# Performance work log

Hardware: AMD Instinct MI355X
Metric: run time of the kernel (lower is better)

## Reference

```python
import math
import jax
import jax.numpy as jnp
from jax import lax

D_MODEL = 2048
BATCH = 4
SEQ = 4096
DEPTH = 4

GRID_W = 64
CTX_LEN = 256
N_MIXERS = 3
EXPAND = 2
D_INNER = EXPAND * D_MODEL
CONV_W = 3
DIFF_HEADS = D_INNER // 128
DIFF_HEAD_DIM = 64
DIFF_V_DIM = 2 * DIFF_HEAD_DIM
WIN_HEAD_DIM = 128
WIN_HEADS = D_INNER // WIN_HEAD_DIM
WIN_KV_HEADS = 8
WIN_GROUP = WIN_HEADS // WIN_KV_HEADS
WINDOW = 128
BLOCK = 128
ROPE_BASE = 10000.0
EPS = 1e-6
NEG_INF = -1e30


def rms_norm(t, g, eps=EPS):
    tf = t.astype(jnp.float32)
    y = tf * lax.rsqrt(jnp.mean(tf * tf, axis=-1, keepdims=True) + eps)
    return (y * g.astype(jnp.float32)).astype(t.dtype)


def modulation(cvec, w_mod, b_mod):
    m = jax.nn.silu(cvec) @ w_mod + b_mod
    return jnp.split(m, 3, axis=-1)


def axial_rope_tables(rows, head_dim, dtype):
    row = jnp.repeat(jnp.arange(rows), GRID_W).astype(jnp.float32)
    col = jnp.tile(jnp.arange(GRID_W), rows).astype(jnp.float32)
    n_freq = head_dim // 4
    inv_freq = ROPE_BASE ** (-(jnp.arange(n_freq, dtype=jnp.float32) / n_freq))
    ang = jnp.concatenate([row[:, None] * inv_freq, col[:, None] * inv_freq], axis=-1)
    return jnp.cos(ang).astype(dtype), jnp.sin(ang).astype(dtype)


def apply_axial_rope(t, cos, sin):
    d = t.shape[-1]
    q4 = d // 4
    tr = t.reshape(t.shape[:-1] + (2, 2, q4))
    t1, t2 = tr[..., 0, :], tr[..., 1, :]
    bshape = (cos.shape[0],) + (1,) * (t.ndim - 3) + (2, q4)
    cs, sn = cos.reshape(bshape), sin.reshape(bshape)
    return jnp.stack([t1 * cs - t2 * sn, t1 * sn + t2 * cs], axis=-2).reshape(t.shape)


def short_conv_branch(h, w_in, conv_w, conv_b, w_out):
    b_gate, c_gate, xt, z = jnp.split(h @ w_in, 4, axis=-1)
    u = c_gate * xt
    n = u.shape[1]
    half = CONV_W // 2
    up = jnp.pad(u, ((0, 0), (half, half), (0, 0)))
    y = sum(up[:, k:k + n] * conv_w[k] for k in range(CONV_W)) + conv_b
    return (b_gate * y * jax.nn.silu(z)) @ w_out


def short_conv_mixer(h, hc, params, need_ctx_out):
    w_in, conv_w, conv_b, w_out = params
    y = short_conv_branch(h, w_in, conv_w, conv_b, w_out)
    yc = short_conv_branch(hc, w_in, conv_w, conv_b, w_out) if need_ctx_out else None
    return y, yc


def _diff_heads(t, g, rope):
    B, L = t.shape[:2]
    t = rms_norm(t.reshape(B, L, DIFF_HEADS, 2, DIFF_HEAD_DIM), g).swapaxes(2, 3)
    if rope is not None:
        t = apply_axial_rope(t, *rope)
    return t


def diff_project(h, w_in, q_norm, k_norm, rope, kv_only):
    B, L, _ = h.shape
    if kv_only:
        k, v = jnp.split(h @ w_in[:, D_INNER:3 * D_INNER], 2, axis=-1)
        q = z = None
    else:
        q, k, v, z = jnp.split(h @ w_in, 4, axis=-1)
        q = _diff_heads(q, q_norm, rope)
    k = _diff_heads(k, k_norm, rope)
    v = v.reshape(B, L, DIFF_HEADS, DIFF_V_DIM)
    return q, k, v, z


def diff_attend(q, k, v, lam):
    s = jnp.einsum("bqmhd,bkmhd->bmhqk", q, k).astype(jnp.float32) * (DIFF_HEAD_DIM ** -0.5)
    p = jax.nn.softmax(s, axis=-1)
    w = p[:, 0] - lam * p[:, 1]
    return jnp.einsum("bhqk,bkhe->bqhe", w.astype(v.dtype), v)


def diff_finish(o, z, sub_norm, lam_init, w_out):
    B, L = o.shape[:2]
    o = rms_norm(o, sub_norm) * (1.0 - lam_init)
    return (o.reshape(B, L, D_INNER) * jax.nn.silu(z)) @ w_out


def diff_attention_mixer(h, hc, params, layer_idx, need_ctx_out, rope):
    w_in, q_norm, k_norm, lq1, lk1, lq2, lk2, sub_norm, w_out = params
    f32 = jnp.float32
    lam_init = 0.8 - 0.6 * math.exp(-0.3 * layer_idx)
    lam = (jnp.exp(jnp.sum(lq1.astype(f32) * lk1.astype(f32)))
           - jnp.exp(jnp.sum(lq2.astype(f32) * lk2.astype(f32))) + lam_init)
    B, L, _ = h.shape
    q, k, v, z = diff_project(h, w_in, q_norm, k_norm, rope, False)
    qc, kc, vc, zc = diff_project(hc, w_in, q_norm, k_norm, None, not need_ctx_out)
    k_all = jnp.concatenate([k, kc], axis=1)
    v_all = jnp.concatenate([v, vc], axis=1)

    def block(i):
        qb = lax.dynamic_slice_in_dim(q, i * BLOCK, BLOCK, axis=1)
        return diff_attend(qb, k_all, v_all, lam)

    o = lax.map(block, jnp.arange(L // BLOCK))
    o = jnp.moveaxis(o, 0, 1).reshape(B, L, DIFF_HEADS, DIFF_V_DIM)
    y = diff_finish(o, z, sub_norm, lam_init, w_out)
    yc = None
    if need_ctx_out:
        oc = diff_attend(qc, kc, vc, lam)
        yc = diff_finish(oc, zc, sub_norm, lam_init, w_out)
    return y, yc


def win_project(h, w_in, q_norm, k_norm, rope, kv_only):
    B, L, _ = h.shape
    kv_w = WIN_KV_HEADS * WIN_HEAD_DIM
    if kv_only:
        k, v = jnp.split(h @ w_in[:, D_INNER:D_INNER + 2 * kv_w], 2, axis=-1)
        q = z = None
    else:
        q, k, v, z = jnp.split(h @ w_in, [D_INNER, D_INNER + kv_w, D_INNER + 2 * kv_w], axis=-1)
        q = rms_norm(q.reshape(B, L, WIN_KV_HEADS, WIN_GROUP, WIN_HEAD_DIM), q_norm)
        if rope is not None:
            q = apply_axial_rope(q, *rope)
    k = rms_norm(k.reshape(B, L, WIN_KV_HEADS, WIN_HEAD_DIM), k_norm)
    if rope is not None:
        k = apply_axial_rope(k, *rope)
    v = v.reshape(B, L, WIN_KV_HEADS, WIN_HEAD_DIM)
    return q, k, v, z


def window_gqa_mixer(h, hc, params, need_ctx_out, rope):
    w_in, q_norm, k_norm, sink, w_out = params
    f32 = jnp.float32
    B, L, _ = h.shape
    scale = WIN_HEAD_DIM ** -0.5
    q, k, v, z = win_project(h, w_in, q_norm, k_norm, rope, False)
    qc, kc, vc, zc = win_project(hc, w_in, q_norm, k_norm, None, not need_ctx_out)
    n_ctx = kc.shape[1]
    sink_logit = sink.astype(f32).reshape(WIN_KV_HEADS, WIN_GROUP, 1, 1)
    pad = ((0, 0), (BLOCK, BLOCK), (0, 0), (0, 0))
    kp, vp = jnp.pad(k, pad), jnp.pad(v, pad)
    band = 3 * BLOCK
    offset = jnp.arange(BLOCK)[:, None] + BLOCK - jnp.arange(band)[None, :]
    in_window = jnp.abs(offset) <= WINDOW

    def block(i):
        qb = lax.dynamic_slice_in_dim(q, i * BLOCK, BLOCK, axis=1)
        kb = lax.dynamic_slice_in_dim(kp, i * BLOCK, band, axis=1)
        vb = lax.dynamic_slice_in_dim(vp, i * BLOCK, band, axis=1)
        kpos = i * BLOCK - BLOCK + jnp.arange(band)
        valid = in_window & ((kpos >= 0) & (kpos < L))[None, :]
        s_band = jnp.einsum("bqngd,bknd->bngqk", qb, kb).astype(f32) * scale
        s_band = jnp.where(valid, s_band, NEG_INF)
        s_ctx = jnp.einsum("bqngd,bknd->bngqk", qb, kc).astype(f32) * scale
        s_sink = jnp.broadcast_to(sink_logit, s_band.shape[:-1] + (1,))
        p = jax.nn.softmax(jnp.concatenate([s_band, s_ctx, s_sink], axis=-1), axis=-1)
        p_band = p[..., :band].astype(v.dtype)
        p_ctx = p[..., band:band + n_ctx].astype(v.dtype)
        return (jnp.einsum("bngqk,bknd->bqngd", p_band, vb)
                + jnp.einsum("bngqk,bknd->bqngd", p_ctx, vc))

    o = lax.map(block, jnp.arange(L // BLOCK))
    o = jnp.moveaxis(o, 0, 1).reshape(B, L, D_INNER)
    y = (o * jax.nn.silu(z)) @ w_out
    yc = None
    if need_ctx_out:
        s = jnp.einsum("bqngd,bknd->bngqk", qc, kc).astype(f32) * scale
        s_sink = jnp.broadcast_to(sink_logit, s.shape[:-1] + (1,))
        p = jax.nn.softmax(jnp.concatenate([s, s_sink], axis=-1), axis=-1)[..., :n_ctx]
        oc = jnp.einsum("bngqk,bknd->bqngd", p.astype(vc.dtype), vc).reshape(B, n_ctx, D_INNER)
        yc = (oc * jax.nn.silu(zc)) @ w_out
    return y, yc


def setup_inputs(seed: int = 0) -> dict:
    key = jax.random.key(seed)
    keys = iter(jax.random.split(key, 64))

    def rnd(shape, scale):
        return jax.random.normal(next(keys), shape, dtype=jnp.float32) * scale

    d_scale = D_MODEL ** -0.5
    e_scale = D_INNER ** -0.5
    kv_w = WIN_KV_HEADS * WIN_HEAD_DIM
    inp = {
        "x": rnd((BATCH, SEQ, D_MODEL), 1.0),
        "c": rnd((BATCH, D_MODEL), 1.0),
        "ctx": rnd((BATCH, CTX_LEN, D_MODEL), 1.0),
        "c_ctx": rnd((D_MODEL,), 1.0),
    }
    for i in range(DEPTH):
        p = f"l{i}_"
        kind = i % N_MIXERS
        inp[p + "norm"] = 1.0 + rnd((D_MODEL,), 0.05)
        inp[p + "w_mod"] = rnd((D_MODEL, 3 * D_MODEL), 0.5 * d_scale)
        inp[p + "b_mod"] = rnd((3 * D_MODEL,), 0.02)
        if kind == 0:
            inp[p + "w_in"] = rnd((D_MODEL, 4 * D_INNER), d_scale)
            inp[p + "conv_w"] = rnd((CONV_W, D_INNER), CONV_W ** -0.5)
            inp[p + "conv_b"] = rnd((D_INNER,), 0.02)
        elif kind == 1:
            inp[p + "w_in"] = rnd((D_MODEL, 4 * D_INNER), d_scale)
            inp[p + "q_norm"] = 1.0 + rnd((DIFF_HEAD_DIM,), 0.05)
            inp[p + "k_norm"] = 1.0 + rnd((DIFF_HEAD_DIM,), 0.05)
            inp[p + "lam_q1"] = rnd((DIFF_HEAD_DIM,), 0.1)
            inp[p + "lam_k1"] = rnd((DIFF_HEAD_DIM,), 0.1)
            inp[p + "lam_q2"] = rnd((DIFF_HEAD_DIM,), 0.1)
            inp[p + "lam_k2"] = rnd((DIFF_HEAD_DIM,), 0.1)
            inp[p + "sub_norm"] = 1.0 + rnd((DIFF_V_DIM,), 0.05)
        else:
            inp[p + "w_in"] = rnd((D_MODEL, 2 * D_INNER + 2 * kv_w), d_scale)
            inp[p + "q_norm"] = 1.0 + rnd((WIN_HEAD_DIM,), 0.05)
            inp[p + "k_norm"] = 1.0 + rnd((WIN_HEAD_DIM,), 0.05)
            inp[p + "sink"] = rnd((WIN_HEADS,), 1.0)
        inp[p + "w_out"] = rnd((D_INNER, D_MODEL), e_scale)
    return inp


def reference(x, c, ctx, c_ctx,
              l0_norm, l0_w_mod, l0_b_mod, l0_w_in, l0_conv_w, l0_conv_b, l0_w_out,
              l1_norm, l1_w_mod, l1_b_mod, l1_w_in, l1_q_norm, l1_k_norm,
              l1_lam_q1, l1_lam_k1, l1_lam_q2, l1_lam_k2, l1_sub_norm, l1_w_out,
              l2_norm, l2_w_mod, l2_b_mod, l2_w_in, l2_q_norm, l2_k_norm, l2_sink, l2_w_out,
              l3_norm, l3_w_mod, l3_b_mod, l3_w_in, l3_conv_w, l3_conv_b, l3_w_out):
# ... rest of the reference not shown
```

## Files before the change

kernel.hip:

```cpp
#include <hip/hip_runtime.h>
#include <hip/hip_cooperative_groups.h>
#include <cstdio>
#include <cstdint>
#define MK_SINGLE 1
namespace pg8 {
#define PG8_LAS __attribute__((address_space(3)))
typedef unsigned short bf16_t;
typedef short bf16x8 __attribute__((ext_vector_type(8)));
typedef float f32x4 __attribute__((ext_vector_type(4)));
typedef unsigned u32x4 __attribute__((ext_vector_type(4)));
constexpr int BM = 256, BK = 64, HALF = 128, HTB = HALF * BK * 2  , STAGE_BYTES = 8 * HTB, NXCD = 8, WGM = 8;

__host__ __device__ __forceinline__ int lds_byte(int r, int c) { const int st = (r >> 4) * 2 + (c >> 5), rr = r & 15, cc = c & 31, ob = rr * 64 + cc * 2; return st * 1024 + (ob ^ (((ob >> 9) & 1) << 5)); }
__host__ __device__ __forceinline__ void stage_rc(int b, int& R, int& C) { const int st = b / 1024, sb = b % 1024, swz = sb ^ (((sb >> 9) & 1) << 5); R = (st >> 1) * 16 + swz / 64; C = (st & 1) * 32 + (swz % 64) / 2; }
__host__ __device__ __forceinline__ int perm32(int rho) { const int n = rho >> 4, i = rho & 15; return 8 * (i >> 2) + 4 * n + (i & 3); }

struct Unit { int pm, pn, ko; };
struct Gemm { const bf16_t* A; const bf16_t* Bt; int M, N, K; int ld = 0; };

struct StaticOrder {
    int nM, nN, nwg, G, c;
    __host__ __device__ void init(int M, int N, int G_, int c_) { nM = M / BM; nN = N / BM; nwg = nM * nN; G = G_; c = c_; }
    __host__ __device__ bool next(int i, Unit& u) const {
        const long L = (long)i * G + c; if (L >= nwg) return false;
// ... 130 lines not shown
                for (int bj = 0; bj < 2; ++bj)
#pragma unroll
                    for (int n = 0; n < 2; ++n) { const f32x4 v = acc[ai][bj][m][n]; ss += (v[0] * v[0] + v[1] * v[1]) + (v[2] * v[2] + v[3] * v[3]); }
                ss += __shfl_xor(ss, 16); ss += __shfl_xor(ss, 32); ps[ai][m] = ss;
                if (fq == 0) xch[(ai * HALF + wr * 64 + m * 16 + fr) * 4 + wc] = ss; }
        asm volatile("s_waitcnt lgkmcnt(0)" ::: "memory"); __builtin_amdgcn_s_barrier(); asm volatile("" ::: "memory");
#pragma unroll
        for (int ai = 0; ai < 2; ++ai)
#pragma unroll
            for (int m = 0; m < 4; ++m) ps[ai][m] += xch[(ai * HALF + wr * 64 + m * 16 + fr) * 4 + (wc ^ 1)];
        const int ldo = isq ? 4096 : 1024;
        bf16_t* B = base + (isq ? (long)pn * BM : SLOT + (long)(pn - 16) * BM) + (size_t)(u.pm * BM + wr * 64 + fr) * ldo + 64 * wc + 16 * fq;
#pragma unroll
        for (int ai = 0; ai < 2; ++ai) {
            const int prow = (4 * u.pm + 2 * ai + wr) & 63;
#pragma unroll
            for (int m = 0; m < 4; ++m) {
                const int pos = w1 ? (16 * m + fr) : prow;
                const float rstd = 1.0f / sqrtf(ps[ai][m] * (1.0f / 128.0f) + 1e-6f);
                f32x4 y[2][2];
#pragma unroll
                for (int bj = 0; bj < 2; ++bj)
#pragma unroll
                    for (int n = 0; n < 2; ++n) y[bj][n] = acc[ai][bj][m][n] * rstd * gg[bj][n];
                if (latent) {
#pragma unroll
                    for (int n = 0; n < 2; ++n) { const float* tp = tab + (pos * 32 + 16 * n + 4 * fq) * 2;
                        const f32x4 A = *(const PG8_GAS f32x4*)tp, Bv = *(const PG8_GAS f32x4*)(tp + 4);
                        const f32x4 c = {A[0], A[2], Bv[0], Bv[2]}, sn = {A[1], A[3], Bv[1], Bv[3]};
                        const f32x4 t1 = y[0][n], t2 = y[1][n]; y[0][n] = t1 * c - t2 * sn; y[1][n] = t1 * sn + t2 * c; }
                }
                bf16_t* rowp = B + (size_t)((ai * HALF + m * 16) * ldo);
#pragma unroll
                for (int bj = 0; bj < 2; ++bj) { const f32x4 v0 = y[bj][0] * osc, v1 = y[bj][1] * osc;
                    u32x4 w; w.x = cvt_pk_bf16(v0[0], v0[1]); w.y = cvt_pk_bf16(v0[2], v0[3]); w.z = cvt_pk_bf16(v1[0], v1[1]); w.w = cvt_pk_bf16(v1[2], v1[3]);
                    *(PG8_GAS u32x4*)(rowp + 8 * bj) = w; }
            }
        }
    }
};
struct EpiConv {
    static constexpr bool PERM = false, AFTER_DRAIN = false;
    bf16_t* U; bf16_t* BZ;
    __device__ __forceinline__ void operator()(const f32x4 (&acc)[2][2][4][2], const Unit& u, int wr, int wc, int fr, int fq) const {
        const int row0 = u.pm * BM + wr * 64 + fr, col0 = u.pn * 64 + wc * 16 + 4 * fq;
#pragma unroll
        for (int ai = 0; ai < 2; ++ai)
#pragma unroll
            for (int m = 0; m < 4; ++m) { const size_t off = (size_t)(row0 + ai * HALF + m * 16) * 4096 + col0;
                const f32x4 bg = acc[ai][0][m][0], cg = acc[ai][0][m][1], xt = acc[ai][1][m][0], z = acc[ai][1][m][1];
                const f32x4 uu = cg * xt; f32x4 bz; bz[0] = bg[0] * silu_f(z[0]); bz[1] = bg[1] * silu_f(z[1]); bz[2] = bg[2] * silu_f(z[2]); bz[3] = bg[3] * silu_f(z[3]);
                u32x2 a; a.x = cvt_pk_bf16(uu[0], uu[1]); a.y = cvt_pk_bf16(uu[2], uu[3]); *(PG8_GAS u32x2*)(U + off) = a;
                u32x2 b; b.x = cvt_pk_bf16(bz[0], bz[1]); b.y = cvt_pk_bf16(bz[2], bz[3]); *(PG8_GAS u32x2*)(BZ + off) = b; }
    }
};
struct EpiResid {
    static constexpr bool PERM = false, AFTER_DRAIN = false;
    const float* xin; float* xout; const float* mod;
    __device__ __forceinline__ void operator()(const f32x4 (&acc)[2][2][4][2], const Unit& u, int wr, int wc, int fr, int fq) const {
        const float* src = xin + (size_t)u.pm * BM * 2048; float* dst = xout + (size_t)u.pm * BM * 2048;
        const float* gate = mod + (u.pm >> 4) * 6144 + 4096;
        const int rl = wr * 64 + fr, col0 = u.pn * BM + wc * 32 + 4 * fq;
        f32x4 gv[2][2];
#pragma unroll
        for (int bj = 0; bj < 2; ++bj)
#pragma unroll
            for (int n = 0; n < 2; ++n) gv[bj][n] = *(const PG8_GAS f32x4*)(gate + col0 + bj * HALF + n * 16);
#pragma unroll
        for (int ai = 0; ai < 2; ++ai)
#pragma unroll
            for (int mp = 0; mp < 2; ++mp) { f32x4 xs[2][2][2];
#pragma unroll
                for (int mm = 0; mm < 2; ++mm) { const size_t off = (size_t)(rl + ai * HALF + (2 * mp + mm) * 16) * 2048 + col0;
#pragma unroll
                    for (int bj = 0; bj < 2; ++bj)
#pragma unroll
                        for (int n = 0; n < 2; ++n) xs[mm][bj][n] = *(const PG8_GAS f32x4*)(src + off + bj * HALF + n * 16); }
#pragma unroll
                for (int mm = 0; mm < 2; ++mm) { const size_t off = (size_t)(rl + ai * HALF + (2 * mp + mm) * 16) * 2048 + col0;
#pragma unroll
                    for (int bj = 0; bj < 2; ++bj)
#pragma unroll
                        for (int n = 0; n < 2; ++n) *(PG8_GAS f32x4*)(dst + off + bj * HALF + n * 16) = xs[mm][bj][n] + gv[bj][n] * acc[ai][bj][2 * mp + mm][n]; }
                asm volatile("" ::: "memory"); }
    }
};
struct EpiSlab {
    static constexpr bool PERM = false, AFTER_DRAIN = false;
    float* slab;
    __device__ __forceinline__ void operator()(const f32x4 (&acc)[2][2][4][2], const Unit& u, int wr, int wc, int fr, int fq) const {
        float* dst = slab + ((size_t)(u.ko >> 9) * 1024 + (size_t)(u.pm - 64) * BM) * 2048;
        const int rl = wr * 64 + fr, col0 = u.pn * BM + wc * 32 + 4 * fq;
#pragma unroll
        for (int ai = 0; ai < 2; ++ai)
#pragma unroll
            for (int m = 0; m < 4; ++m) { const size_t off = (size_t)(rl + ai * HALF + m * 16) * 2048 + col0;
#pragma unroll
                for (int bj = 0; bj < 2; ++bj)
#pragma unroll
                    for (int n = 0; n < 2; ++n) *(PG8_GAS f32x4*)(dst + off + bj * HALF + n * 16) = acc[ai][bj][m][n]; }
    }
};
template <class Epi, class Sched, bool ALIGN_EPI = false, bool SP2 = false>
__device__ __forceinline__ void gemm_phase(PG8_LAS unsigned char* lds, const Gemm g, const Sched& S, const Epi& E) {
    int tid_ = threadIdx.x; asm volatile("" : "+v"(tid_));
    const int tid = tid_, wid = __builtin_amdgcn_readfirstlane(tid >> 6), lane = tid & 63, wr = wid >> 2, wc = wid & 3, fr = lane & 15, fq = lane >> 4;
// ... 91 lines not shown
#pragma unroll
            for (int b = 0; b < 2; ++b)
#pragma unroll
                for (int m = 0; m < 4; ++m)
#pragma unroll
                    for (int n = 0; n < 2; ++n) acc[a][b][m][n] = (f32x4){0.f, 0.f, 0.f, 0.f};
        cur = nxt; cA = nA; cB = nB; ++ui;
        if constexpr (ALIGN_EPI) { if (wr == 1) PG8_BAR; }
    }
    PG8_WAIT_V(0);
    if constexpr (!ALIGN_EPI) { if (wr == 0) PG8_BAR; }
    PG8_BAR;
    if constexpr (Epi::AFTER_DRAIN) { E.fused(acc, cur, wr, wc, fr, fq, lds, wid, lane); S.done(cur); }
#undef PG8_SA
#undef PG8_SB
#undef PG8_STAGE
#undef PG8_LDA
#undef PG8_LDB
#undef PG8_MMA
#undef PG8_WAIT_V
#undef PG8_WAIT_L
#undef PG8_BAR
#undef PG8_SCHED
}
}
namespace cg = cooperative_groups;
#define LAS __attribute__((address_space(3)))
#define GAS __attribute__((address_space(1)))
typedef unsigned short bf16;
typedef unsigned v4u __attribute__((ext_vector_type(4)));
typedef unsigned v2u __attribute__((ext_vector_type(2)));
typedef float f32x4 __attribute__((ext_vector_type(4)));
typedef float f32x16 __attribute__((ext_vector_type(16)));
typedef short bf16x8 __attribute__((ext_vector_type(8)));
typedef short s16x4 __attribute__((ext_vector_type(4)));
typedef float f32x2_t __attribute__((ext_vector_type(2)));
typedef __bf16 bf16x2_t __attribute__((ext_vector_type(2)));

constexpr int DM = 2048, DI = 4096, SEQ = 4096, ML = 16384, MC = 1024, MT = ML + MC;
constexpr float EPS = 1e-6f, LOG2E = 1.4426950408889634f;
constexpr float LAM_INIT1 = 0.35550906f;
constexpr int NWAVES = 8, NPH = 21;
constexpr int LDS_BYTES = 147456, LDS_BARST = LDS_BYTES - 64;

constexpr size_t MiB = 1u << 20;
constexpr size_t WS_MOD = 0, MOD_ZERO_BYTES = 512 * 1024;
constexpr size_t WS_BAR = 496 * 1024;
constexpr size_t WS_TAB = 1 * MiB;
constexpr size_t WS_WTIN = 2 * MiB, WS_WTOUT = 66 * MiB;
constexpr size_t WS_HA = 82 * MiB;
constexpr size_t WS_CBUF = 150 * MiB;
constexpr size_t WS_SLOT = 160 * MiB, SLOT_BYTES = 136 * MiB;
constexpr size_t WS_SLAB = WS_SLOT + 4 * SLOT_BYTES;
constexpr size_t WS_END = WS_SLAB + 64 * MiB;

__device__ __forceinline__ unsigned f2bf(float f) { unsigned u = __builtin_bit_cast(unsigned, f); return (u + 0x7fffu + ((u >> 16) & 1u)) >> 16; }
__device__ __forceinline__ unsigned pk2(float lo, float hi) { f32x2_t v = {lo, hi}; bf16x2_t b = __builtin_convertvector(v, bf16x2_t); return __builtin_bit_cast(unsigned, b); }
__device__ __forceinline__ float bflo(unsigned w) { return __builtin_bit_cast(float, w << 16); }
__device__ __forceinline__ float bfhi(unsigned w) { return __builtin_bit_cast(float, w & 0xffff0000u); }
__device__ __forceinline__ float wave_sum(float v) {
#pragma unroll
    for (int o = 1; o < 64; o <<= 1) v += __shfl_xor(v, o);
    return v;
}
__device__ __forceinline__ float wave_max(float v) {
#pragma unroll
    for (int o = 1; o < 64; o <<= 1) v = fmaxf(v, __shfl_xor(v, o));
    return v;
}
#define LDS_WAIT() asm volatile("s_waitcnt lgkmcnt(0)" ::: "memory")
__device__ __forceinline__ int crow(int r, int hi) { return (r & 3) + 8 * (r >> 2) + 4 * hi; }

enum { MAP_ID = 0, MAP_P32 = 1, MAP_CONV = 2, MAP_DIFF = 3, MAP_WIN = 4 };
template <int MAP> __device__ __forceinline__ int colmap(int slot) {
    if (MAP == MAP_ID) return slot;
    if (MAP == MAP_P32) return (slot & ~31) + pg8::perm32(slot & 31);
    const int pn = slot >> 8, s = slot & 255, bj = s >> 7, wc = (s >> 5) & 3, n = (s >> 4) & 1, q = s & 15;
    if (MAP == MAP_WIN) return pn < 20 ? pn * 256 + 64 * wc + 32 * bj + 16 * n + q : (slot & ~31) + pg8::perm32(slot & 31);
    if (MAP == MAP_DIFF) return pn < 32 ? pn * 256 + 64 * wc + 32 * bj + 16 * n + q : (slot & ~31) + pg8::perm32(slot & 31);
    return (2 * bj + n) * 4096 + 64 * pn + 16 * wc + q;
}
template <int MAP> __device__ __forceinline__ void transpose_item(const float* W, int K, int N, bf16* WT, LAS float* scr, int item, int lane) {
    const int nblk = N / 32, kb = item / nblk, nb = item % nblk, k0 = 64 * kb, n0 = 32 * nb;
    const int col = colmap<MAP>(n0 + (lane & 31));
    float tv[32];
#pragma unroll
    for (int i = 0; i < 32; ++i) { const int kk = 2 * i + (lane >> 5); tv[i] = ((const GAS float*)W)[(size_t)(k0 + kk) * N + col]; }
#pragma unroll
    for (int i = 0; i < 32; ++i) { const int kk = 2 * i + (lane >> 5); scr[kk * 33 + (lane & 31)] = tv[i]; }
    LDS_WAIT();
    const int c = lane & 7;
#pragma unroll
    for (int j = 0; j < 4; ++j) { const int n = (lane >> 3) + 8 * j; const LAS float* s = scr + (8 * c) * 33 + n;
        v4u o; o.x = pk2(s[0 * 33], s[1 * 33]); o.y = pk2(s[2 * 33], s[3 * 33]); o.z = pk2(s[4 * 33], s[5 * 33]); o.w = pk2(s[6 * 33], s[7 * 33]);
        *(GAS v4u*)(WT + (size_t)(n0 + n) * K + k0 + 8 * c) = o; }
    LDS_WAIT();
}
template <int MAP> __device__ __forceinline__ void transpose_all(const float* W, int K, int N, bf16* WT, LAS float* scr, int gw, int NGW, int lane) {
    const int items = (K / 64) * (N / 32);
    for (int it = gw; it < items; it += NGW) transpose_item<MAP>(W, K, N, WT, scr, it, lane);
}

struct Args { const float* in[38]; float* out; unsigned char* ws; int ph_lo, ph_hi; };
__device__ __forceinline__ const float* argp(int i) { const char* k = (const char*)__builtin_amdgcn_kernarg_segment_ptr(); asm volatile("" : "+s"(k)); const float* p = *(const float* const*)(k + 8 * i); return (const float*)(const GAS float*)p; }

__device__ __forceinline__ void mod_item(float* mod, LAS float* scr, int it, int lane) {
    const int l = it / 1536, r = it % 1536, kc = r / 96, cb = r % 96, k0 = kc * 128, col = cb * 64 + lane;
// ... 14 lines not shown
    if (kc == 0) { const float b = bm[col];
#pragma unroll
        for (int bi = 0; bi < 5; ++bi) acc[bi] += b; }
#pragma unroll
    for (int bi = 0; bi < 5; ++bi) atomicAdd(mod + (size_t)(l * 5 + bi) * 6144 + col, acc[bi]);
    LDS_WAIT();
}

__device__ __forceinline__ void norm_row(const float* src, const float* g, const float* md, bf16* dst, int lane, const float* slab = nullptr, const float* gate = nullptr, float* upd = nullptr) {
    const GAS f32x4* xr = (const GAS f32x4*)src + lane;
    f32x4 v[8]; float s = 0.f;
#pragma unroll
    for (int j = 0; j < 8; ++j) v[j] = xr[64 * j];
    if (slab) {
#pragma unroll
        for (int j = 0; j < 8; ++j) { f32x4 a = {0.f, 0.f, 0.f, 0.f};
#pragma unroll
            for (int ks = 0; ks < 8; ++ks) a += *((const GAS f32x4*)(slab + (size_t)ks * 1024 * 2048) + 64 * j + lane);
            v[j] += a * *((const GAS f32x4*)gate + 64 * j + lane); *((GAS f32x4*)upd + 64 * j + lane) = v[j]; }
    }
#pragma unroll
    for (int j = 0; j < 8; ++j) s += (v[j].x * v[j].x + v[j].y * v[j].y) + (v[j].z * v[j].z + v[j].w * v[j].w);
    const float rstd = 1.0f / sqrtf(wave_sum(s) * (1.0f / 2048.0f) + EPS);
#pragma unroll
    for (int j = 0; j < 8; ++j) { const int col = 256 * j + 4 * lane;
        const f32x4 g4 = *(const GAS f32x4*)(g + col), sh = *(const GAS f32x4*)(md + col), sc = *(const GAS f32x4*)(md + 2048 + col);
        const f32x4 y = (v[j] * rstd) * g4 * (sc + 1.0f) + sh;
        v2u o; o.x = pk2(y.x, y.y); o.y = pk2(y.z, y.w); *(GAS v2u*)(dst + col) = o; }
}

__device__ __forceinline__ void conv_item(const bf16* U, const bf16* BZ, bf16* Gd, const float* cw, const float* cb, int item, int tid) {
    const int r0 = 16 * item, col = 8 * tid;
    int s0, s1; if (r0 < ML) { s0 = r0 & ~4095; s1 = s0 + 4096; } else { s0 = ML + ((r0 - ML) & ~255); s1 = s0 + 256; }
    float w0[8], w1[8], w2[8], bb[8];
#pragma unroll
    for (int h = 0; h < 2; ++h) { const f32x4 a = *(const f32x4*)(cw + col + 4 * h), b = *(const f32x4*)(cw + 4096 + col + 4 * h), c = *(const f32x4*)(cw + 8192 + col + 4 * h), d = *(const f32x4*)(cb + col + 4 * h);
#pragma unroll
        for (int e = 0; e < 4; ++e) { w0[4 * h + e] = a[e]; w1[4 * h + e] = b[e]; w2[4 * h + e] = c[e]; bb[4 * h + e] = d[e]; } }
    const v4u zero = {0u, 0u, 0u, 0u};
    v4u prev = (r0 > s0) ? *(const GAS v4u*)(U + (size_t)(r0 - 1) * 4096 + col) : zero;
    v4u cur = *(const GAS v4u*)(U + (size_t)r0 * 4096 + col);
#pragma unroll 4
    for (int i = 0; i < 16; ++i) { const int r = r0 + i;
        const v4u nxt = (r + 1 < s1) ? *(const GAS v4u*)(U + (size_t)(r + 1) * 4096 + col) : zero;
        const v4u bz = *(const GAS v4u*)(BZ + (size_t)r * 4096 + col);
        v4u o;
#pragma unroll
        for (int w = 0; w < 4; ++w) {
            const float y0 = w0[2 * w] * bflo(prev[w]) + w1[2 * w] * bflo(cur[w]) + w2[2 * w] * bflo(nxt[w]) + bb[2 * w];
            const float y1 = w0[2 * w + 1] * bfhi(prev[w]) + w1[2 * w + 1] * bfhi(cur[w]) + w2[2 * w + 1] * bfhi(nxt[w]) + bb[2 * w + 1];
            o[w] = pk2(bflo(bz[w]) * y0, bfhi(bz[w]) * y1); }
        *(GAS v4u*)(Gd + (size_t)r * 4096 + col) = o;
        prev = cur; cur = nxt; }
}

template <int HD> __device__ __forceinline__ void qknorm_item(bf16* X, int ld, int item, const v4u raw, const float* gain, float oscale, const float2* tab, int lane) {
    constexpr int LPH = HD / 8, NF = HD / 4;
    const int parts = ld / 512, row = item / parts, part = item % parts, col = (part * 64 + lane) * 8, d0 = col % HD;
    bf16* p = X + (size_t)row * ld + col;
    float v[8];
#pragma unroll
    for (int w = 0; w < 4; ++w) { v[2 * w] = bflo(raw[w]); v[2 * w + 1] = bfhi(raw[w]); }
    float ss = 0.f;
#pragma unroll
    for (int e = 0; e < 8; ++e) ss += v[e] * v[e];
#pragma unroll
    for (int o = 1; o < LPH; o <<= 1) ss += __shfl_xor(ss, o);
    const float rstd = 1.0f / sqrtf(ss * (1.0f / HD) + EPS);
#pragma unroll
    for (int e = 0; e < 8; ++e) v[e] = v[e] * rstd * gain[d0 + e];
    float pv[8];
#pragma unroll
    for (int e = 0; e < 8; ++e) pv[e] = __shfl_xor(v[e], LPH / 4);
    if (row < ML) {
        const int t = row & 4095, axis = d0 / (HD / 2), half = (d0 / NF) & 1, f0 = d0 % NF, pos = axis ? (t & 63) : (t >> 6);
        const float2* cs = tab + pos * NF + f0;
#pragma unroll
        for (int e = 0; e < 8; ++e) { const float2 c = cs[e]; v[e] = half ? (pv[e] * c.y + v[e] * c.x) : (v[e] * c.x - pv[e] * c.y); }
    }
    v4u o;
#pragma unroll
    for (int w = 0; w < 4; ++w) o[w] = pk2(v[2 * w] * oscale, v[2 * w + 1] * oscale);
    *(GAS v4u*)p = o;
}
template <int HD> __device__ __forceinline__ void qknorm_all(bf16* X, int ld, int nitems, const float* gain, float oscale, const float2* tab, int gw, int NGW, int lane) {
    const int parts = ld / 512;
    for (int it = gw * 4; it < nitems; it += NGW * 4) {
        v4u raw[4];
#pragma unroll
        for (int j = 0; j < 4; ++j) { const int item = it + j, row = item / parts, part = item % parts; raw[j] = *(const GAS v4u*)(X + (size_t)row * ld + (part * 64 + lane) * 8); }
#pragma unroll
        for (int j = 0; j < 4; ++j) qknorm_item<HD>(X, ld, it + j, raw[j], gain, oscale, tab, lane);
    }
}

__device__ __forceinline__ s16x4 vtr(const LAS unsigned char* p) { typedef short v4i16_t __attribute__((ext_vector_type(4))); return __builtin_bit_cast(s16x4, __builtin_amdgcn_ds_read_tr16_b64_v4i16((LAS v4i16_t*)p)); }
template <bool DIFF, int VAR = 0>
__device__ __forceinline__ void attn_phase(LAS unsigned char* lds, const bf16* Q, bf16* O, const bf16* K, const bf16* V, const bf16* Z, const int ldk,
                                           const float shift2, const float lam, const float* subnorm, const float* sink, const float oscale, const int G, const int vcu) {
    int tid_ = threadIdx.x; asm volatile("" : "+v"(tid_));
    const int tid = tid_, lane = tid & 63, wid = __builtin_amdgcn_readfirstlane(tid >> 6), r32 = lane & 31, hi = lane >> 5;
    constexpr int KSTR = 272, VSTR = 320, KBYTES = 64 * KSTR, STAGE = KBYTES + 64 * VSTR, XOFF = 0, WSOFF = 3 * STAGE;
    static_assert(WSOFF + 8 * 128 <= LDS_BARST && 65536 <= 3 * STAGE, "attention LDS map");
    constexpr int DSTEPS = DIFF ? 4 : 8;
    const int nunits = DIFF ? 128 * 34 : 2048;
    const int skey = tid >> 4, scc = tid & 15;
// ... 228 lines not shown
        transpose_all<MAP_ID>(argp(10), DI, DM, WTout, scr, gw, NGW, lane);
#ifdef PROBE_DUP_TRANS
        transpose_all<MAP_CONV>(argp(7), DM, 4 * DI, WTin, scr, gw, NGW, lane);
        transpose_all<MAP_ID>(argp(10), DI, DM, WTout, scr, gw, NGW, lane);
#endif
        for (int it = gw; it < 6144; it += NGW) mod_item(mod, scr, it, lane);
        if (bx == 0) {
            for (int i = tid; i < 64 * 16; i += NWAVES * 64) { const int pos = i >> 4, f = i & 15; const float ang = (float)pos * exp2f(-(float)f * (13.287712379549449f / 16.0f)); tab64[i] = make_float2(cosf(ang), sinf(ang)); }
            for (int i = tid; i < 64 * 32; i += NWAVES * 64) { const int pos = i >> 5, f = i & 31; const float ang = (float)pos * exp2f(-(float)f * (13.287712379549449f / 32.0f)); tab128[i] = make_float2(cosf(ang), sinf(ang)); }
        }
        SEAM(0);
    }
#pragma unroll
    for (int l = 0; l < 4; ++l) {
        const int base = 1 + 5 * l, kind = (l == 3) ? 0 : l;
        const int LB = l == 0 ? 4 : l == 1 ? 11 : l == 2 ? 23 : 31, LW = l == 0 ? 10 : l == 1 ? 22 : l == 2 ? 30 : 37;
#define XCUR (l == 0 ? argp(0) : (const float*)(const GAS float*)a.out)
#define CCUR (l == 0 ? argp(2) : (const float*)cbuf)
        const int m1 = (l == 3) ? ML : MT;
        if (IN(base)) { PHASE_LOCALS
            if (l > 0) {
                if (kind == 0) transpose_all<MAP_CONV>(argp(LB + 3), DM, 4 * DI, WTin, scr, gw, NGW, lane);
                else if (kind == 1) transpose_all<MAP_DIFF>(argp(LB + 3), DM, 4 * DI, WTin, scr, gw, NGW, lane);
                else transpose_all<MAP_WIN>(argp(LB + 3), DM, 2 * DI + 2048, WTin, scr, gw, NGW, lane);
                transpose_all<MAP_ID>(argp(LW), DI, DM, WTout, scr, gw, NGW, lane);
            }
#ifdef PROBE_DUP_TRANS
            if (l > 0) {
                if (kind == 0) transpose_all<MAP_CONV>(argp(LB + 3), DM, 4 * DI, WTin, scr, gw, NGW, lane);
                else if (kind == 1) transpose_all<MAP_DIFF>(argp(LB + 3), DM, 4 * DI, WTin, scr, gw, NGW, lane);
                else transpose_all<MAP_WIN>(argp(LB + 3), DM, 2 * DI + 2048, WTin, scr, gw, NGW, lane);
                transpose_all<MAP_ID>(argp(LW), DI, DM, WTout, scr, gw, NGW, lane);
            }
#endif
            const float* xc = XCUR; const float* cc = CCUR; const float* ng = argp(LB);
            float* slab = (float*)(ws + WS_SLAB); (void)slab;
            for (int row = gw; row < m1; row += NGW) { const bool lat = row < ML;
                if (lat || l == 0) norm_row(lat ? xc + (size_t)row * DM : cc + (size_t)(row - ML) * DM, ng, mod + (size_t)(l * 5 + (lat ? (row >> 12) : 4)) * 6144, HA + (size_t)row * DM, lane);
                else { const float* prev = l == 1 ? argp(2) : (const float*)cbuf;
                    norm_row(prev + (size_t)(row - ML) * DM, ng, mod + (size_t)(l * 5 + 4) * 6144, HA + (size_t)row * DM, lane, slab + (size_t)(row - ML) * DM, mod + (size_t)((l - 1) * 5 + 4) * 6144 + 4096, cbuf + (size_t)(row - ML) * DM); } }
#ifdef PROBE_DUP_NORMCONV
            {
            const float* xc = XCUR; const float* cc = CCUR; const float* ng = argp(LB);
            float* slab = (float*)(ws + WS_SLAB); (void)slab;
            for (int row = gw; row < m1; row += NGW) { const bool lat = row < ML;
                if (lat || l == 0) norm_row(lat ? xc + (size_t)row * DM : cc + (size_t)(row - ML) * DM, ng, mod + (size_t)(l * 5 + (lat ? (row >> 12) : 4)) * 6144, HA + (size_t)row * DM, lane);
                else { const float* prev = l == 1 ? argp(2) : (const float*)cbuf;
                    norm_row(prev + (size_t)(row - ML) * DM, ng, mod + (size_t)(l * 5 + 4) * 6144, HA + (size_t)row * DM, lane, slab + (size_t)(row - ML) * DM, mod + (size_t)((l - 1) * 5 + 4) * 6144 + 4096, cbuf + (size_t)(row - ML) * DM); } }
            }
#endif
            SEAM(base);
        }
        if (IN(base + 1)) { PHASE_LOCALS
            if (kind == 0) { pg8::Gemm g{HA, WTin, m1, 4 * DI, DM}; pg8::StaticOrder S; S.init(m1, 4 * DI, G, bx); pg8::EpiConv E{S0, S1};

#ifndef NO_G1C
                pg8::gemm_phase<pg8::EpiConv, pg8::StaticOrder, true, true>(lds, g, S, E);
#ifdef PROBE_DUP_G1
                pg8::gemm_phase<pg8::EpiConv, pg8::StaticOrder, true, true>(lds, g, S, E);
#endif
#endif
 }
            else if (kind == 1) { pg8::Gemm g{HA, WTin, m1, 4 * DI, DM}; pg8::StaticOrder S; S.init(m1, 4 * DI, G, bx); typedef pg8::EpiDiff<(long)(SLOT_BYTES / 2)> EpiS1; EpiS1 E{S0, argp(LB + 4), argp(LB + 5), (const float*)tab64, 0.125f * LOG2E};

#if !defined(NO_G1S) && !defined(NO_G1S1)
                pg8::gemm_phase<EpiS1, pg8::StaticOrder, true, true>(lds, g, S, E);
#ifdef PROBE_DUP_G1
                pg8::gemm_phase<EpiS1, pg8::StaticOrder, true, true>(lds, g, S, E);
#endif
#endif
 }
            else { pg8::Gemm g{HA, WTin, m1, 2 * DI + 2048, DM}; pg8::StaticOrder S; S.init(m1, 2 * DI + 2048, G, bx); typedef pg8::EpiWin<(long)(SLOT_BYTES / 2), (long)MT> EpiS2; EpiS2 E{S0, argp(LB + 4), argp(LB + 5), (const float*)tab128, 0.08838834764831845f * LOG2E, (LAS float*)(lds + 131072)};

#if !defined(NO_G1S) && !defined(NO_G1S2)
                pg8::gemm_phase<EpiS2, pg8::StaticOrder, true, true>(lds, g, S, E);
#ifdef PROBE_DUP_G1
                pg8::gemm_phase<EpiS2, pg8::StaticOrder, true, true>(lds, g, S, E);
#endif
#endif
 }
            SEAM(base + 1);
        }
        if (kind == 0 && IN(base + 2)) { PHASE_LOCALS
            if (kind == 0) { for (int it = bx; it < m1 / 16; it += G) conv_item(S0, S1, S2, argp(LB + 4), argp(LB + 5), it, tid); }
#ifdef PROBE_DUP_NORMCONV
            if (kind == 0) { for (int it = bx; it < m1 / 16; it += G) conv_item(S0, S1, S2, argp(LB + 4), argp(LB + 5), it, tid); }
#endif
            else if (kind == 1) {
                qknorm_all<64>(S0, DI, MT * 8, argp(LB + 4), 0.125f * LOG2E, tab64, gw, NGW, lane);
                qknorm_all<64>(S1, DI, MT * 8, argp(LB + 5), 1.0f, tab64, gw, NGW, lane);
            } else {
                qknorm_all<128>(S0, DI, ML * 8, argp(LB + 4), 0.08838834764831845f * LOG2E, tab128, gw, NGW, lane);
                qknorm_all<128>(S1, 1024, MT * 2, argp(LB + 5), 1.0f, tab128, gw, NGW, lane);
            }
            SEAM(base + 2);
        }
        if (kind != 0 && IN(base + 3)) { PHASE_LOCALS
            if (kind == 1) {
                const float gq = wave_max(fabsf(argp(LB + 4)[lane])), gk = wave_max(fabsf(argp(LB + 5)[lane]));
                const float d1 = wave_sum(argp(LB + 6)[lane] * argp(LB + 7)[lane]), d2 = wave_sum(argp(LB + 8)[lane] * argp(LB + 9)[lane]);
                const float lam = expf(d1) - expf(d2) + LAM_INIT1;
#ifndef NO_ATTN1
#ifdef PROBE_DUP_ATTN
                attn_phase<true, PROBE_DUP_ATTN - 1>(lds, S0, (bf16*)(ws + WS_END), S1, S2, S3, DI, 8.0f * gq * gk * LOG2E, lam, argp(LB + 10), nullptr, 1.0f - LAM_INIT1, G, vcu);
#endif
                attn_phase<true>(lds, S0, S0, S1, S2, S3, DI, 8.0f * gq * gk * LOG2E, lam, argp(LB + 10), nullptr, 1.0f - LAM_INIT1, G, vcu);
#endif
            } else {
                const float gq = wave_max(fmaxf(fabsf(argp(LB + 4)[lane]), fabsf(argp(LB + 4)[lane + 64]))), gk = wave_max(fmaxf(fabsf(argp(LB + 5)[lane]), fabsf(argp(LB + 5)[lane + 64])));
#ifndef NO_ATTN2
#ifdef PROBE_DUP_WATTN
                attn_phase<false>(lds, S0, (bf16*)(ws + WS_END), S1, S1 + (size_t)MT * 1024, S3, 1024, 11.313708498984761f * gq * gk * LOG2E, 0.f, nullptr, argp(LB + 6), 1.0f, G, vcu);
#endif
                attn_phase<false>(lds, S0, S0, S1, S1 + (size_t)MT * 1024, S3, 1024, 11.313708498984761f * gq * gk * LOG2E, 0.f, nullptr, argp(LB + 6), 1.0f, G, vcu);
#endif
            }
            SEAM(base + 3);
        }
        if (IN(base + 4)) { PHASE_LOCALS
            { pg8::Gemm g{kind == 0 ? S2 : S0, WTout, ML, DM, DI}; pg8::StaticOrder S; S.init(ML, DM, G, bx);
              pg8::EpiResid E{XCUR, (float*)(GAS float*)a.out, mod + (size_t)l * 5 * 6144};
              pg8::gemm_phase<pg8::EpiResid, pg8::StaticOrder, G2_ALIGN, true>(lds, g, S, E);
#ifdef PROBE_DUP_G2L0
              if (l == 0) pg8::gemm_phase<pg8::EpiResid, pg8::StaticOrder, G2_ALIGN, true>(lds, g, S, E);
#endif
            }
            if (l < 2) {
                pg8::Gemm g{kind == 0 ? S2 : S0, WTout, MT, DM, 512, DI}; pg8::SplitOrder S{bx, G}; pg8::EpiSlab E{(float*)(ws + WS_SLAB)};
#ifndef NO_SPLIT
                pg8::gemm_phase<pg8::EpiSlab, pg8::SplitOrder, true, true>(lds, g, S, E);
#endif
            }
            SEAM(base + 4);
        }
    }
#undef IN
#undef SEAM
}

// ... 30 lines not shown
```

Baseline: 7.514 ms.

## Fuse short convolution into in-projection GEMM epilogue with halo fixup pass

The gated short convolution now runs inside the in-projection GEMM epilogue. Neighbouring rows are exchanged through lane shuffles, and across wave blocks through LDS. Tile-boundary rows are written to a small float halo buffer and patched by a light fixup pass. This removes the round trip of writing U and BZ to global memory and re-reading them in a separate conv phase. In exchange the epilogue gets extra shuffles, a barrier and more register pressure, and the boundary handling is intricate.

```diff
diff --git a/kernel.hip b/kernel.hip
--- a/kernel.hip
+++ b/kernel.hip
@@ -206,6 +206,50 @@
                 const f32x4 uu = cg * xt; f32x4 bz; bz[0] = bg[0] * silu_f(z[0]); bz[1] = bg[1] * silu_f(z[1]); bz[2] = bg[2] * silu_f(z[2]); bz[3] = bg[3] * silu_f(z[3]);
                 u32x2 a; a.x = cvt_pk_bf16(uu[0], uu[1]); a.y = cvt_pk_bf16(uu[2], uu[3]); *(PG8_GAS u32x2*)(U + off) = a;
                 u32x2 b; b.x = cvt_pk_bf16(bz[0], bz[1]); b.y = cvt_pk_bf16(bz[2], bz[3]); *(PG8_GAS u32x2*)(BZ + off) = b; }
+    }
+};
+struct EpiConvF {
+    static constexpr bool PERM = false, AFTER_DRAIN = false;
+    bf16_t* G; float* H; const float* cw; const float* cb; PG8_LAS float* xch; int ntiles;
+    __device__ __forceinline__ void operator()(const f32x4 (&acc)[2][2][4][2], const Unit& u, int wr, int wc, int fr, int fq) const {
+        const int col0 = u.pn * 64 + wc * 16 + 4 * fq, lane = fr + 16 * fq;
+        const f32x4 w0 = *(const PG8_GAS f32x4*)(cw + col0), w1 = *(const PG8_GAS f32x4*)(cw + 4096 + col0), w2 = *(const PG8_GAS f32x4*)(cw + 8192 + col0), bb = *(const PG8_GAS f32x4*)(cb + col0);
+        f32x4 uu[2][4], bzv[2][4];
+#pragma unroll
+        for (int ai = 0; ai < 2; ++ai)
+#pragma unroll
+            for (int m = 0; m < 4; ++m) { const f32x4 bg = acc[ai][0][m][0], cg = acc[ai][0][m][1], xt = acc[ai][1][m][0], z = acc[ai][1][m][1];
+                uu[ai][m] = cg * xt; f32x4 b; b[0] = bg[0] * silu_f(z[0]); b[1] = bg[1] * silu_f(z[1]); b[2] = bg[2] * silu_f(z[2]); b[3] = bg[3] * silu_f(z[3]); bzv[ai][m] = b; }
+        PG8_LAS float* xw = xch + wc * 16 + 4 * fq;
+#pragma unroll
+        for (int ai = 0; ai < 2; ++ai) { const int b = 2 * ai + wr;
+            if (fr == 0) *(PG8_LAS f32x4*)(xw + (b * 2 + 0) * 64) = uu[ai][0];
+            if (fr == 15) *(PG8_LAS f32x4*)(xw + (b * 2 + 1) * 64) = uu[ai][3]; }
+        asm volatile("s_waitcnt lgkmcnt(0)" ::: "memory"); __builtin_amdgcn_s_barrier(); asm volatile("" ::: "memory");
+        const int upl = (lane & 48) | ((fr + 15) & 15), dnl = (lane & 48) | ((fr + 1) & 15);
+        const f32x4 zero4 = {0.f, 0.f, 0.f, 0.f};
+#pragma unroll
+        for (int ai = 0; ai < 2; ++ai) { const int b = 2 * ai + wr;
+            const f32x4 prevX = b > 0 ? *(const PG8_LAS f32x4*)(xw + ((b - 1) * 2 + 1) * 64) : zero4;
+            const f32x4 nextX = b < 3 ? *(const PG8_LAS f32x4*)(xw + ((b + 1) * 2 + 0) * 64) : zero4;
+#pragma unroll
+            for (int m = 0; m < 4; ++m) {
+                const f32x4 su = (m > 0 && fr == 15) ? uu[ai][m > 0 ? m - 1 : 0] : uu[ai][m];
+                const f32x4 sd = (m < 3 && fr == 0) ? uu[ai][m < 3 ? m + 1 : 3] : uu[ai][m];
+                f32x4 up, dn;
+#pragma unroll
+                for (int e = 0; e < 4; ++e) { up[e] = __shfl(su[e], upl); dn[e] = __shfl(sd[e], dnl); }
+                if (m == 0 && fr == 0) up = prevX;
+                if (m == 3 && fr == 15) dn = nextX;
+                const f32x4 mid = w1 * uu[ai][m] + bb, y = w0 * up + mid + w2 * dn, g = bzv[ai][m] * y;
+                const size_t row = (size_t)u.pm * BM + ai * HALF + wr * 64 + m * 16 + fr;
+                u32x2 o; o.x = cvt_pk_bf16(g[0], g[1]); o.y = cvt_pk_bf16(g[2], g[3]); *(PG8_GAS u32x2*)(G + row * 4096 + col0) = o;
+                if (b == 0 && m == 0 && fr == 0) { float* h = H + ((size_t)u.pm * 2 + 0) * 4096 + col0; const size_t hs = (size_t)ntiles * 2 * 4096;
+                    *(PG8_GAS f32x4*)h = uu[ai][m]; *(PG8_GAS f32x4*)(h + hs) = mid + w2 * dn; *(PG8_GAS f32x4*)(h + 2 * hs) = bzv[ai][m]; }
+                if (b == 3 && m == 3 && fr == 15) { float* h = H + ((size_t)u.pm * 2 + 1) * 4096 + col0; const size_t hs = (size_t)ntiles * 2 * 4096;
+                    *(PG8_GAS f32x4*)h = uu[ai][m]; *(PG8_GAS f32x4*)(h + hs) = w0 * up + mid; *(PG8_GAS f32x4*)(h + 2 * hs) = bzv[ai][m]; }
+            }
+        }
     }
 };
 struct EpiResid {
@@ -403,7 +447,8 @@
 constexpr size_t WS_CBUF = 150 * MiB;
 constexpr size_t WS_SLOT = 160 * MiB, SLOT_BYTES = 136 * MiB;
 constexpr size_t WS_SLAB = WS_SLOT + 4 * SLOT_BYTES;
-constexpr size_t WS_END = WS_SLAB + 64 * MiB;
+constexpr size_t WS_HALO = WS_SLAB + 64 * MiB;
+constexpr size_t WS_END = WS_HALO + 8 * MiB;
 
 __device__ __forceinline__ unsigned f2bf(float f) { unsigned u = __builtin_bit_cast(unsigned, f); return (u + 0x7fffu + ((u >> 16) & 1u)) >> 16; }
 __device__ __forceinline__ unsigned pk2(float lo, float hi) { f32x2_t v = {lo, hi}; bf16x2_t b = __builtin_convertvector(v, bf16x2_t); return __builtin_bit_cast(unsigned, b); }
@@ -524,6 +569,21 @@
             o[w] = pk2(bflo(bz[w]) * y0, bfhi(bz[w]) * y1); }
         *(GAS v4u*)(Gd + (size_t)r * 4096 + col) = o;
         prev = cur; cur = nxt; }
+}
+
+__device__ __forceinline__ void convfix_item(bf16* Gd, const float* H, const float* cw, int ntiles, int item, int tid) {
+    const int pm = item >> 1, sd = item & 1, col = 8 * tid;
+    if (pm >= 64) return;
+    if (sd == 0 ? (pm & 15) == 0 : (pm & 15) == 15) return;
+    const size_t hs = (size_t)ntiles * 2 * 4096;
+    const float* h = H + ((size_t)pm * 2 + sd) * 4096 + col;
+    const float* hn = H + ((size_t)(sd ? pm + 1 : pm - 1) * 2 + (sd ? 0 : 1)) * 4096 + col;
+    const float* w = cw + (sd ? 8192 : 0) + col;
+    v4u o;
+#pragma unroll
+    for (int hh = 0; hh < 2; ++hh) { const f32x4 un = *(const GAS f32x4*)(hn + 4 * hh), yp = *(const GAS f32x4*)(h + hs + 4 * hh), bz = *(const GAS f32x4*)(h + 2 * hs + 4 * hh), ww = *(const GAS f32x4*)(w + 4 * hh);
+        const f32x4 g = bz * (yp + ww * un); o[2 * hh] = pk2(g[0], g[1]); o[2 * hh + 1] = pk2(g[2], g[3]); }
+    *(GAS v4u*)(Gd + ((size_t)pm * 256 + (sd ? 255 : 0)) * 4096 + col) = o;
 }
 
 template <int HD> __device__ __forceinline__ void qknorm_item(bf16* X, int ld, int item, const v4u raw, const float* gain, float oscale, const float2* tab, int lane) {
@@ -858,12 +918,12 @@
             SEAM(base);
         }
         if (IN(base + 1)) { PHASE_LOCALS
-            if (kind == 0) { pg8::Gemm g{HA, WTin, m1, 4 * DI, DM}; pg8::StaticOrder S; S.init(m1, 4 * DI, G, bx); pg8::EpiConv E{S0, S1};
+            if (kind == 0) { pg8::Gemm g{HA, WTin, m1, 4 * DI, DM}; pg8::StaticOrder S; S.init(m1, 4 * DI, G, bx); pg8::EpiConvF E{S2, (float*)(ws + WS_HALO), argp(LB + 4), argp(LB + 5), (LAS float*)(lds + 131072), m1 / 256};
 
 #ifndef NO_G1C
-                pg8::gemm_phase<pg8::EpiConv, pg8::StaticOrder, true, true>(lds, g, S, E);
+                pg8::gemm_phase<pg8::EpiConvF, pg8::StaticOrder, true, true>(lds, g, S, E);
 #ifdef PROBE_DUP_G1
-                pg8::gemm_phase<pg8::EpiConv, pg8::StaticOrder, true, true>(lds, g, S, E);
+                pg8::gemm_phase<pg8::EpiConvF, pg8::StaticOrder, true, true>(lds, g, S, E);
 #endif
 #endif
  }
@@ -888,9 +948,9 @@
             SEAM(base + 1);
         }
         if (kind == 0 && IN(base + 2)) { PHASE_LOCALS
-            if (kind == 0) { for (int it = bx; it < m1 / 16; it += G) conv_item(S0, S1, S2, argp(LB + 4), argp(LB + 5), it, tid); }
+            if (kind == 0) { for (int it = bx; it < (m1 / 256) * 2; it += G) convfix_item(S2, (const float*)(ws + WS_HALO), argp(LB + 4), m1 / 256, it, tid); }
 #ifdef PROBE_DUP_NORMCONV
-            if (kind == 0) { for (int it = bx; it < m1 / 16; it += G) conv_item(S0, S1, S2, argp(LB + 4), argp(LB + 5), it, tid); }
+            if (kind == 0) { for (int it = bx; it < (m1 / 256) * 2; it += G) convfix_item(S2, (const float*)(ws + WS_HALO), argp(LB + 4), m1 / 256, it, tid); }
 #endif
             else if (kind == 1) {
                 qknorm_all<64>(S0, DI, MT * 8, argp(LB + 4), 0.125f * LOG2E, tab64, gw, NGW, lane);
```

Result: faster. 7.353 ms (-2.2%).
